# Kernel optimization log

Hardware: AMD Instinct MI355X
Metric: run time of the kernel (lower is better)

## Reference

```python
import jax, jax.numpy as jnp
from jax import lax
import numpy as np

D_MODEL = 2048
BATCH = 16
SEQ = 2048
DEPTH = 2

GRID_W = 64
Q_BLOCK = 128
ROPE_THETA = 10000.0
EPS = 1e-6

GQA_HEADS = 6
GQA_KV_HEADS = 2
GQA_HEAD_DIM = 128
GQA_WIDTH = GQA_HEADS * GQA_HEAD_DIM
GQA_KV_WIDTH = GQA_KV_HEADS * GQA_HEAD_DIM

MLA_HEADS = 4
MLA_Q_LORA = 512
MLA_KV_LORA = 256
MLA_NOPE_DIM = 128
MLA_ROPE_DIM = 64
MLA_V_DIM = 128
MLA_WIDTH = MLA_HEADS * MLA_V_DIM

SSD_HEADS = 12
SSD_HEAD_DIM = 64
SSD_GROUPS = 2
SSD_STATE = 128
SSD_CONV = 5
SSD_CHUNK = 128
SSD_INNER = SSD_HEADS * SSD_HEAD_DIM
SSD_CONV_DIM = SSD_INNER + 2 * SSD_GROUPS * SSD_STATE

MIX_WIDTH = GQA_WIDTH + MLA_WIDTH + SSD_INNER
IN_SPLITS = (GQA_WIDTH, GQA_KV_WIDTH, GQA_KV_WIDTH, MLA_Q_LORA, MLA_KV_LORA, MLA_ROPE_DIM, SSD_INNER, SSD_CONV_DIM, 2 * SSD_HEADS)
IN_COLS = GQA_WIDTH + 2 * GQA_KV_WIDTH + MLA_Q_LORA + MLA_KV_LORA + MLA_ROPE_DIM + SSD_INNER + SSD_CONV_DIM + 2 * SSD_HEADS

FFN_HIDDEN = -(-8 * D_MODEL // (3 * 256)) * 256


def rms_norm(x, g):
    xf = x.astype(jnp.float32)
    y = xf * lax.rsqrt(jnp.mean(xf * xf, axis=-1, keepdims=True) + EPS)
    return (y * g).astype(x.dtype)


def axial_rope_tables(seq_len, rot_dim, dtype):
    rows = seq_len // GRID_W
    row_idx = jnp.repeat(jnp.arange(rows), GRID_W).astype(jnp.float32)
    col_idx = jnp.tile(jnp.arange(GRID_W), rows).astype(jnp.float32)
    axis_dim = rot_dim // 2
    inv_freq = jnp.power(ROPE_THETA, -jnp.arange(0, axis_dim, 2, dtype=jnp.float32) / axis_dim)
    ang_r = row_idx[:, None] * inv_freq[None, :]
    ang_c = col_idx[:, None] * inv_freq[None, :]
    return (jnp.cos(ang_r).astype(dtype), jnp.sin(ang_r).astype(dtype),
            jnp.cos(ang_c).astype(dtype), jnp.sin(ang_c).astype(dtype))


def rotate(x, cos, sin):
    x1, x2 = jnp.split(x, 2, axis=-1)
    cos = cos[:, None, :]
    sin = sin[:, None, :]
    return jnp.concatenate([x1 * cos - x2 * sin, x1 * sin + x2 * cos], axis=-1)


def apply_axial_rope(x, tables):
    cos_r, sin_r, cos_c, sin_c = tables
    x_row, x_col = jnp.split(x, 2, axis=-1)
    return jnp.concatenate([rotate(x_row, cos_r, sin_r), rotate(x_col, cos_c, sin_c)], axis=-1)


def blocked_attention(q, k, v, scale):
    b, s, h, dk = q.shape
    hkv, dv = k.shape[2], v.shape[-1]
    rep = h // hkv
    nb = s // Q_BLOCK
    qb = q.reshape(b, nb, Q_BLOCK, hkv, rep, dk).transpose(1, 0, 2, 3, 4, 5)

    def attend(q_blk):
        logits = jnp.einsum('bqgrd,bsgd->bgrqs', q_blk, k).astype(jnp.float32) * scale
        probs = jax.nn.softmax(logits, axis=-1).astype(v.dtype)
        return jnp.einsum('bgrqs,bsgd->bqgrd', probs, v)

    out = lax.map(attend, qb)
    return out.transpose(1, 0, 2, 3, 4, 5).reshape(b, s, h * dv)


def segsum(a):
    t = a.shape[-1]
    a_rep = jnp.broadcast_to(a[..., :, None], a.shape + (t,))
    strict_lower = jnp.tril(jnp.ones((t, t), dtype=bool), k=-1)
    seg = jnp.cumsum(jnp.where(strict_lower, a_rep, 0.0), axis=-2)
    lower = jnp.tril(jnp.ones((t, t), dtype=bool))
    return jnp.where(lower, seg, -jnp.inf)


def ssd_chunked(x, dt, a_neg, bm, cm):
    b, s, h, p = x.shape
    g, n = bm.shape[2], bm.shape[3]
    e = h // g
    nc = s // SSD_CHUNK
    f32 = jnp.float32
    xd = (x.astype(f32) * dt[..., None]).reshape(b, nc, SSD_CHUNK, g, e, p)
    a = (dt * a_neg).reshape(b, nc, SSD_CHUNK, g, e).transpose(0, 3, 4, 1, 2)
    bc = bm.astype(f32).reshape(b, nc, SSD_CHUNK, g, n)
    cc = cm.astype(f32).reshape(b, nc, SSD_CHUNK, g, n)
    a_cs = jnp.cumsum(a, axis=-1)
    cb = jnp.einsum('bclgn,bcsgn->bgcls', cc, bc)
    w_diag = cb[:, :, None] * jnp.exp(segsum(a))
    y_diag = jnp.einsum('bgecls,bcsgep->bclgep', w_diag, xd)
    to_end = jnp.exp(a_cs[..., -1:] - a_cs).transpose(0, 3, 4, 1, 2)
    states = jnp.einsum('bclgn,bclgep->bcgepn', bc, xd * to_end[..., None])
    states = jnp.concatenate([jnp.zeros_like(states[:, :1]), states], axis=1)
    chunk_a = jnp.pad(a_cs[..., -1], ((0, 0), (0, 0), (0, 0), (1, 0)))
    chunk_decay = jnp.exp(segsum(chunk_a))
    states = jnp.einsum('bgezc,bcgepn->bzgepn', chunk_decay, states)[:, :-1]
    from_start = jnp.exp(a_cs).transpose(0, 3, 4, 1, 2)
    y_off = jnp.einsum('bclgn,bcgepn->bclgep', cc, states) * from_start[..., None]
    return (y_diag + y_off).reshape(b, s, h, p)


def depthwise_centred_conv(x, w):
    pad = SSD_CONV // 2
    return lax.conv_general_dilated(x, w[:, None, :], window_strides=(1,), padding=[(pad, pad)],
                                    dimension_numbers=('NWC', 'WIO', 'NWC'), feature_group_count=x.shape[-1])


def gqa_group(q, k, v, q_norm_g, k_norm_g, rope):
    b, s = q.shape[:2]
    q = q.reshape(b, s, GQA_HEADS, GQA_HEAD_DIM)
    k = k.reshape(b, s, GQA_KV_HEADS, GQA_HEAD_DIM)
    v = v.reshape(b, s, GQA_KV_HEADS, GQA_HEAD_DIM)
    q = apply_axial_rope(rms_norm(q, q_norm_g), rope)
    k = apply_axial_rope(rms_norm(k, k_norm_g), rope)
    return blocked_attention(q, k, v, GQA_HEAD_DIM ** -0.5)


def mla_group(c_q, c_kv, k_pe, q_norm_g, w_uq, kv_norm_g, w_ukv, rope):
    b, s = c_q.shape[:2]
    q = (rms_norm(c_q, q_norm_g) @ w_uq).reshape(b, s, MLA_HEADS, MLA_NOPE_DIM + MLA_ROPE_DIM)
    q_nope, q_pe = q[..., :MLA_NOPE_DIM], q[..., MLA_NOPE_DIM:]
    kv = (rms_norm(c_kv, kv_norm_g) @ w_ukv).reshape(b, s, MLA_HEADS, MLA_NOPE_DIM + MLA_V_DIM)
    k_nope, v = kv[..., :MLA_NOPE_DIM], kv[..., MLA_NOPE_DIM:]
    q_pe = apply_axial_rope(q_pe, rope)
    k_pe = apply_axial_rope(k_pe[:, :, None, :], rope)
    q = jnp.concatenate([q_nope, q_pe], axis=-1)
    k = jnp.concatenate([k_nope, jnp.broadcast_to(k_pe, (b, s, MLA_HEADS, MLA_ROPE_DIM))], axis=-1)
    return blocked_attention(q, k, v, (MLA_NOPE_DIM + MLA_ROPE_DIM) ** -0.5)


def ssd_group(z, xbc, dt_raw, conv_w, conv_b, dt_bias, a_log, d_skip, norm_g):
    b, s = z.shape[:2]
    xbc = jax.nn.silu(depthwise_centred_conv(xbc, conv_w) + conv_b)
    xs, bm, cm = jnp.split(xbc, [SSD_INNER, SSD_INNER + SSD_GROUPS * SSD_STATE], axis=-1)
    xs = xs.reshape(b, s, SSD_HEADS, SSD_HEAD_DIM)
    bm = bm.reshape(b, s, SSD_GROUPS, SSD_STATE)
    cm = cm.reshape(b, s, SSD_GROUPS, SSD_STATE)
    dt = jax.nn.softplus(dt_raw.reshape(b, s, 2, SSD_HEADS).astype(jnp.float32) + dt_bias)
    a_neg = -jnp.exp(a_log.astype(jnp.float32))
    y_fwd = ssd_chunked(xs, dt[:, :, 0], a_neg[0], bm, cm)
    flip = lambda t: jnp.flip(t, axis=1)
    y_bwd = flip(ssd_chunked(flip(xs), flip(dt[:, :, 1]), a_neg[1], flip(bm), flip(cm)))
    y = y_fwd + y_bwd + xs * d_skip[:, None]
    y = y.reshape(b, s, SSD_INNER) * jax.nn.silu(z)
    y = rms_norm(y.reshape(b, s, SSD_GROUPS, SSD_INNER // SSD_GROUPS), norm_g.reshape(SSD_GROUPS, -1))
    return y.reshape(b, s, SSD_INNER)


def hybrid_mixer(h, w_in, q_norm_g, k_norm_g, mla_q_norm_g, w_uq, mla_kv_norm_g, w_ukv,
                 conv_w, conv_b, dt_bias, a_log, d_skip, ssd_norm_g, w_out, rope_a, rope_b):
    proj = h @ w_in
    idx = np.cumsum(IN_SPLITS)[:-1].tolist()
    q_a, k_a, v_a, cq_b, ckv_b, kpe_b, z_c, xbc_c, dt_c = jnp.split(proj, idx, axis=-1)
    o_a = gqa_group(q_a, k_a, v_a, q_norm_g, k_norm_g, rope_a)
    o_b = mla_group(cq_b, ckv_b, kpe_b, mla_q_norm_g, w_uq, mla_kv_norm_g, w_ukv, rope_b)
    o_c = ssd_group(z_c, xbc_c, dt_c, conv_w, conv_b, dt_bias, a_log, d_skip, ssd_norm_g)
    o = jnp.concatenate([o_a.astype(h.dtype), o_b.astype(h.dtype), o_c.astype(h.dtype)], axis=-1)
    return o @ w_out


def swiglu_ffn(h, w_gate_up, w_down):
    gate, up = jnp.split(h @ w_gate_up, 2, axis=-1)
    return (jax.nn.silu(gate) * up) @ w_down


def setup_inputs(seed: int = 0) -> dict:
    key = jax.random.key(seed)
    ks = iter(jax.random.split(key, 32))
    f32 = jnp.float32
    D, L = D_MODEL, DEPTH

    def nrm(shape, std):
        return std * jax.random.normal(next(ks), shape, f32)

    def gain(shape):
        return 1.0 + nrm(shape, 0.02)

    dt_init = jnp.exp(jax.random.uniform(next(ks), (L, 2, SSD_HEADS), f32, np.log(1e-3), np.log(1e-1)))
    dt_bias = dt_init + jnp.log(-jnp.expm1(-dt_init))
    a_log = jnp.log(jax.random.uniform(next(ks), (L, 2, SSD_HEADS), f32, 1.0, 16.0))
    return {
        'x': nrm((BATCH, SEQ, D), 1.0),
        'c': nrm((BATCH, D), 1.0),
        'w_ada': nrm((L, D, 6 * D), 0.5 * D ** -0.5),
        'b_ada': nrm((L, 6 * D), 0.01),
        'norm1_g': gain((L, D)),
        'norm2_g': gain((L, D)),
        'w_in': nrm((L, D, IN_COLS), D ** -0.5),
        'q_norm_g': gain((L, GQA_HEAD_DIM)),
        'k_norm_g': gain((L, GQA_HEAD_DIM)),
        'mla_q_norm_g': gain((L, MLA_Q_LORA)),
        'w_uq': nrm((L, MLA_Q_LORA, MLA_HEADS * (MLA_NOPE_DIM + MLA_ROPE_DIM)), MLA_Q_LORA ** -0.5),
        'mla_kv_norm_g': gain((L, MLA_KV_LORA)),
        'w_ukv': nrm((L, MLA_KV_LORA, MLA_HEADS * (MLA_NOPE_DIM + MLA_V_DIM)), MLA_KV_LORA ** -0.5),
        'conv_w': nrm((L, SSD_CONV, SSD_CONV_DIM), SSD_CONV ** -0.5),
        'conv_b': nrm((L, SSD_CONV_DIM), 0.01),
        'dt_bias': dt_bias,
        'a_log': a_log,
        'd_skip': gain((L, SSD_HEADS)),
        'ssd_norm_g': gain((L, SSD_INNER)),
        'w_out': nrm((L, MIX_WIDTH, D), MIX_WIDTH ** -0.5),
        'w_gate_up': nrm((L, D, 2 * FFN_HIDDEN), D ** -0.5),
        'w_down': nrm((L, FFN_HIDDEN, D), FFN_HIDDEN ** -0.5),
        'final_norm_g': gain((D,)),
    }


def reference(x, c, w_ada, b_ada, norm1_g, norm2_g, w_in, q_norm_g, k_norm_g, mla_q_norm_g, w_uq,
              mla_kv_norm_g, w_ukv, conv_w, conv_b, dt_bias, a_log, d_skip, ssd_norm_g, w_out,
              w_gate_up, w_down, final_norm_g):
    seq_len = x.shape[1]
    rope_a = axial_rope_tables(seq_len, GQA_HEAD_DIM, x.dtype)
    rope_b = axial_rope_tables(seq_len, MLA_ROPE_DIM, x.dtype)
    c_act = jax.nn.silu(c)
    for l in range(DEPTH):
        mod = c_act @ w_ada[l] + b_ada[l]
        shift1, scale1, gate1, shift2, scale2, gate2 = [m[:, None, :] for m in jnp.split(mod, 6, axis=-1)]
        h = rms_norm(x, norm1_g[l]) * (1 + scale1) + shift1
        mix = hybrid_mixer(h, w_in[l], q_norm_g[l], k_norm_g[l], mla_q_norm_g[l], w_uq[l], mla_kv_norm_g[l],
                           w_ukv[l], conv_w[l], conv_b[l], dt_bias[l], a_log[l], d_skip[l], ssd_norm_g[l],
                           w_out[l], rope_a, rope_b)
        x = x + gate1 * mix
        h = rms_norm(x, norm2_g[l]) * (1 + scale2) + shift2
# ... rest of the reference not shown
```

## Files before the change

### kernel.hip

```cpp
#include <hip/hip_runtime.h>
#include <hip/hip_cooperative_groups.h>
#include <cstdio>
#include <cstdint>
namespace cg = cooperative_groups;

#define LAS __attribute__((address_space(3)))
typedef unsigned short bf16_t;
typedef short bf16x8 __attribute__((ext_vector_type(8)));
typedef short s16x4 __attribute__((ext_vector_type(4)));
typedef float f32x2 __attribute__((ext_vector_type(2)));
typedef float f32x4 __attribute__((ext_vector_type(4)));
typedef float f32x16 __attribute__((ext_vector_type(16)));
typedef unsigned u32x2 __attribute__((ext_vector_type(2)));
typedef unsigned u32x4 __attribute__((ext_vector_type(4)));

constexpr int NB = 16, S = 2048, D = 2048, T = NB * S, DEPTH = 2;
constexpr int INC = 4184, INP = 4352;
constexpr int FF = 5632;
constexpr int C_QA = 0, C_KA = 768, C_VA = 1024, C_CQ = 1280, C_CKV = 1792, C_KPE = 2048, C_Z = 2112, C_XBC = 2880, C_DT = 4160;
constexpr float EPS = 1e-6f;
constexpr int MODW = 6 * D;

constexpr size_t al256(size_t x) { return (x + 255) / 256 * 256; }
constexpr size_t WS_CTL = 0;
// ... 371 lines not shown
        RESC(alB); __syncthreads();
        SBAR(); qkt<DK>(pA0, pA1, K_lds, qr, r32, hi);
        finishSM(pB0, pB1, alB, l_reg, pa0, pa1, pa2, pa3); SBAR();
        if (SDEPTH == 1 || j + 3 < NT) SLOAD(SE, (j + 1 + SDEPTH) * KVBLK); SBAR();
        pv_d0(o, vb0 + (int)SHM_V, pa0, pa1, pa2, pa3); partialSM<DK>(pA0, pA1, m_reg, mnA, alA);
        __syncthreads(); SWAIT(); SWRITE(1, SO);
        RESC(alA); __syncthreads();
    }
    SBAR(); qkt<DK>(pB0, pB1, K_lds + SHM_K, qr, r32, hi);
    finishSM(pA0, pA1, alA, l_reg, pa0, pa1, pa2, pa3); SBAR();
    pv_d0(o, vb0, pa0, pa1, pa2, pa3); partialSM<DK>(pB0, pB1, m_reg, mnB, alB);
    __syncthreads(); RESC(alB);
    finishSM(pB0, pB1, alB, l_reg, pa0, pa1, pa2, pa3); SBAR();
    pv_d0(o, vb0 + (int)SHM_V, pa0, pa1, pa2, pa3);
    if (hi == 0) li_l[r32] = l_reg; asm volatile("s_waitcnt lgkmcnt(0)" ::: "memory");
    float rli[16];
#pragma unroll
    for (int r = 0; r < 16; ++r) rli[r] = __builtin_amdgcn_rcpf(li_l[crow(r, hi)]);
    bf16_t* Ow = Ob + (long)(wid * QBLK) * LDO;
#pragma unroll
    for (int r = 0; r < 16; ++r) { int orow = crow(r, hi);
#pragma unroll
        for (int d0 = 0; d0 < 4; ++d0) Ow[(long)orow * LDO + d0 * 32 + r32] = f2bf(o[d0][r] * rli[r]); }
#undef SLOAD
#undef SWRITE
#undef SWAIT
#undef RESC
}

template <int DK, int LDQ, int LDK, int LDV, int LDO>
__device__ __forceinline__ void attn_simple_body(const bf16_t* __restrict__ Qb, const bf16_t* __restrict__ Kh, const bf16_t* __restrict__ Vh,
                                                 bf16_t* __restrict__ Ob, int seq, char* lds) {
    using C = Cfg<DK>;
    constexpr int SHM_V = C::SHM_V, SHM_K = C::SHM_K, NKC = C::NKC, ND0 = C::ND0;
    const int tid = opaque_tid(), wid = tid >> 6, lane = tid & 63, r32 = lane & 31, hi = lane >> 5;
    char* V_lds = lds; char* K_lds = lds + 2 * SHM_V;
    float* ws = (float*)(lds + 2 * SHM_V + 2 * SHM_K) + wid * 64; float* li_l = ws; float* al_l = ws + 32;
    float m_reg = -1e30f, l_reg = 0; f32x16 o[4] = {}; bf16x8 qr[ND0];
    const bf16_t* Qw = Qb + (long)(wid * QBLK + r32) * LDQ + hi * 8;
#pragma unroll
    for (int d0 = 0; d0 < ND0; ++d0) qr[d0] = *reinterpret_cast<const bf16x8*>(Qw + d0 * 16);
    const int sr = tid >> 4, sc = (tid & 15) * 8, vst0 = v_st(sr, sc), vst1 = v_st(32 + sr, sc);
    const int vb0 = (int)(uintptr_t)V_lds + v_rd_base(lane);
    bf16x8 vs0, vs1, ks[NKC];
#define SLOAD1(k0) do { vs0 = *reinterpret_cast<const bf16x8*>(&Vh[(long)((k0) + sr) * LDV + sc]); vs1 = *reinterpret_cast<const bf16x8*>(&Vh[(long)((k0) + 32 + sr) * LDV + sc]); \
    _Pragma("unroll") for (int c_ = 0; c_ < NKC; ++c_) { const int id_ = tid + 512 * c_, kr_ = id_ / (DK / 8), kc_ = id_ % (DK / 8); ks[c_] = *reinterpret_cast<const bf16x8*>(&Kh[(long)((k0) + kr_) * LDK + kc_ * 8]); } } while (0)
#define SWRITE1(b) do { *(bf16x8*)(V_lds + (b) * SHM_V + vst0) = vs0; *(bf16x8*)(V_lds + (b) * SHM_V + vst1) = vs1; \
    _Pragma("unroll") for (int c_ = 0; c_ < NKC; ++c_) { const int id_ = tid + 512 * c_, kr_ = id_ / (DK / 8), kc_ = id_ % (DK / 8); *(bf16x8*)(K_lds + (b) * SHM_K + kswz<DK>(kr_, kc_ * 16)) = ks[c_]; } } while (0)
    f32x16 pA0, pA1; float mnA, alA; bf16x8 pa0, pa1, pa2, pa3; const int NT = seq / KVBLK;
    SLOAD1(0); asm volatile("s_waitcnt vmcnt(0)" ::: "memory"); SWRITE1(0); __syncthreads();
    for (int j = 0; j < NT; ++j) {
        const int cb = j & 1;
        if (j + 1 < NT) SLOAD1((j + 1) * KVBLK);
        SBAR(); qkt<DK>(pA0, pA1, K_lds + cb * SHM_K, qr, r32, hi);
        partialSM<DK>(pA0, pA1, m_reg, mnA, alA);
        if (__any(alA < 1.f)) { if (hi == 0) al_l[r32] = alA; asm volatile("s_waitcnt lgkmcnt(0)" ::: "memory");
#pragma unroll
            for (int d = 0; d < 4; ++d)
#pragma unroll
                for (int r = 0; r < 16; ++r) o[d][r] *= al_l[crow(r, hi)]; }
        finishSM(pA0, pA1, alA, l_reg, pa0, pa1, pa2, pa3); SBAR();
        pv_d0(o, vb0 + cb * SHM_V, pa0, pa1, pa2, pa3);
        if (j + 1 < NT) { SWRITE1(cb ^ 1); }
        __syncthreads();
    }
    if (hi == 0) li_l[r32] = l_reg; asm volatile("s_waitcnt lgkmcnt(0)" ::: "memory");
    float rli[16];
#pragma unroll
    for (int r = 0; r < 16; ++r) rli[r] = __builtin_amdgcn_rcpf(li_l[crow(r, hi)]);
    bf16_t* Ow = Ob + (long)(wid * QBLK) * LDO;
#pragma unroll
    for (int r = 0; r < 16; ++r) { int orow = crow(r, hi);
#pragma unroll
        for (int d0 = 0; d0 < 4; ++d0) Ow[(long)orow * LDO + d0 * 32 + r32] = f2bf(o[d0][r] * rli[r]); }
#undef SLOAD1
#undef SWRITE1
}
}

__device__ __forceinline__ void transpose_item(const float* W, int K, int N, int NPAD, bf16_t* WT, int mode, LAS float* scr, int item, int) {
    const int lane = opaque_tid() & 63;
    const int nblk = NPAD / 32, kb = item / nblk, nb = item % nblk, k0 = 64 * kb, n0 = 32 * nb;
    const int ncol = n0 + (lane & 31); const bool okc = ncol < N;
#pragma unroll 8
    for (int i = 0; i < 32; ++i) { const int kk = 2 * i + (lane >> 5); scr[kk * 33 + (lane & 31)] = okc ? W[(size_t)(k0 + kk) * N + ncol] : 0.f; }
    LDS_WAIT(); asm volatile("" ::: "memory");
    const int c = lane & 7;
#pragma unroll
    for (int j = 0; j < 4; ++j) { const int n = (lane >> 3) + 8 * j; const LAS float* s = scr + (8 * c) * 33 + n;
        u32x4 o; o.x = cvt_pk_bf16(s[0 * 33], s[1 * 33]); o.y = cvt_pk_bf16(s[2 * 33], s[3 * 33]); o.z = cvt_pk_bf16(s[4 * 33], s[5 * 33]); o.w = cvt_pk_bf16(s[6 * 33], s[7 * 33]);
        int nn = n0 + n, drow = nn;
        if (mode == 1) { drow = (nn < FF) ? ((nn >> 7) * 256 + (nn & 127)) : (((nn - FF) >> 7) * 256 + 128 + ((nn - FF) & 127)); }
        *(u32x4*)(WT + (size_t)drow * K + k0 + 8 * c) = o; }
    LDS_WAIT(); asm volatile("" ::: "memory");
}

__device__ __forceinline__ void mod_item(const Params& p, int item, LAS float* ldsf, int) {
    const int tid = opaque_tid();
    const int l = item / 192, col0 = (item % 192) * 64, wave = tid >> 6, lane = tid & 63;
    const float* cin = p.in[1]; const float* wada = p.in[2] + (size_t)l * D * MODW; const float* bada = p.in[3] + (size_t)l * MODW;
    float* mod = (float*)(p.ws + WS_MOD) + (size_t)l * NB * MODW;
    __syncthreads();
    for (int i = 0; i < 64; ++i) { const int idx = tid + 512 * i, b = idx >> 11, k = idx & 2047; ldsf[k * 16 + b] = silu_f(cin[idx]); }
    __syncthreads();
    float acc[16];
#pragma unroll
    for (int b = 0; b < 16; ++b) acc[b] = 0.f;
    const float* wp = wada + (size_t)(wave * 256) * MODW + col0 + lane;
    for (int k = 0; k < 256; ++k) {
        const float wv = wp[(size_t)k * MODW];
        const LAS f32x4* sp = (const LAS f32x4*)(ldsf + (wave * 256 + k) * 16);
#pragma unroll
        for (int q = 0; q < 4; ++q) { const f32x4 s4 = sp[q];
#pragma unroll
            for (int j = 0; j < 4; ++j) acc[q * 4 + j] = fmaf(s4[j], wv, acc[q * 4 + j]); }
    }
    __syncthreads();
#pragma unroll
    for (int b = 0; b < 16; ++b) ldsf[(wave * 16 + b) * 64 + lane] = acc[b];
    __syncthreads();
#pragma unroll
    for (int q = 0; q < 2; ++q) { const int o = tid + 512 * q, b = o >> 6, cl = o & 63; float s = 0.f;
#pragma unroll
        for (int w = 0; w < 8; ++w) s += ldsf[(w * 16 + b) * 64 + cl];
        mod[(size_t)b * MODW + col0 + cl] = s + bada[col0 + cl]; }
    __syncthreads();
}

__device__ __forceinline__ void norm_mod_phase(const float* x, const float* g, const float* modl, int shift_off, int scale_off, bf16_t* outp, int gw, int NGW, int) {
    const int lane = opaque_tid() & 63; gw = opaque_s(gw);
    for (int row = gw; row < T; row += NGW) {
        const int b = row >> 11;
        const f32x4* xr = (const f32x4*)(x + (size_t)row * D) + lane;
        f32x4 v[8]; float ss = 0.f;
#pragma unroll
        for (int j = 0; j < 8; ++j) { v[j] = xr[64 * j]; ss += (v[j][0] * v[j][0] + v[j][1] * v[j][1]) + (v[j][2] * v[j][2] + v[j][3] * v[j][3]); }
        ss = wave_sum(ss);
        const float rstd = rsqrtf(ss * (1.f / D) + EPS);
        const float* mb = modl + (size_t)b * MODW;
#pragma unroll
        for (int j = 0; j < 8; ++j) { const int c = (lane + 64 * j) * 4;
            const f32x4 g4 = *(const f32x4*)(g + c), sc4 = *(const f32x4*)(mb + scale_off + c), sh4 = *(const f32x4*)(mb + shift_off + c);
            const f32x4 y = (v[j] * rstd) * g4 * (sc4 + 1.f) + sh4;
            u32x2 w; w.x = cvt_pk_bf16(y[0], y[1]); w.y = cvt_pk_bf16(y[2], y[3]);
            *(u32x2*)(outp + (size_t)row * D + c) = w; }
    }
}

__device__ __forceinline__ void prep_phase(const Params& p, int layer, int gw, int NGW, int) {
    const int lane = opaque_tid() & 63; gw = opaque_s(gw);
    bf16_t* proj = (bf16_t*)(p.ws + WS_PROJ);
    bf16_t* KB = (bf16_t*)(p.ws + WS_KB); bf16_t* XBC = (bf16_t*)(p.ws + WS_XBC); float* DT = (float*)(p.ws + WS_DT);
    const float* tab = (const float*)(p.ws + WS_TAB);
    const float* tAc = tab, *tAs = tab + 2048, *tBc = tab + 4096, *tBs = tab + 4096 + 1024;
    const float* qg = p.in[7] + layer * 128; const float* kg = p.in[8] + layer * 128;
    const float* cqg = p.in[9] + layer * 512; const float* ckvg = p.in[11] + layer * 256;
    const float* convw = p.in[13] + (size_t)layer * 5 * 1280; const float* convb = p.in[14] + layer * 1280;
    const float* dtbias = p.in[15] + layer * 24;
    for (int row = gw; row < T; row += NGW) {
        const int s = row & (S - 1), ri = s >> 6, ci = s & 63;
        bf16_t* pr = proj + (size_t)row * INP;
        {
            const int e = lane + (lane & 32), axis = lane >> 5, fi = lane & 31, idx = axis ? ci : ri;
            const float cs = tAc[idx * 32 + fi], sn = tAs[idx * 32 + fi];
#pragma unroll
            for (int hh = 0; hh < 8; ++hh) {
                bf16_t* base = pr + 128 * hh;
                float x1 = bf2f(base[e]), x2 = bf2f(base[e + 32]);
                const float ss = wave_sum(x1 * x1 + x2 * x2);
                const float r = rsqrtf(ss * (1.f / 128.f) + EPS);
                const float* gg = hh < 6 ? qg : kg;
                x1 = x1 * r * gg[e]; x2 = x2 * r * gg[e + 32];
                base[e] = f2bf(x1 * cs - x2 * sn); base[e + 32] = f2bf(x1 * sn + x2 * cs);
            }
        }
        {
            bf16_t* base = pr + C_CQ + lane * 8;
            const bf16x8 v = *(const bf16x8*)base; float f[8]; float ss = 0.f;
#pragma unroll
            for (int j = 0; j < 8; ++j) { f[j] = bfs2f(v[j]); ss += f[j] * f[j]; }
            ss = wave_sum(ss); const float r = rsqrtf(ss * (1.f / 512.f) + EPS);
            const f32x4 g0 = *(const f32x4*)(cqg + lane * 8), g1 = *(const f32x4*)(cqg + lane * 8 + 4);
            u32x4 w; w.x = cvt_pk_bf16(f[0] * r * g0[0], f[1] * r * g0[1]); w.y = cvt_pk_bf16(f[2] * r * g0[2], f[3] * r * g0[3]);
            w.z = cvt_pk_bf16(f[4] * r * g1[0], f[5] * r * g1[1]); w.w = cvt_pk_bf16(f[6] * r * g1[2], f[7] * r * g1[3]);
            *(u32x4*)base = w;
        }
        {
            bf16_t* base = pr + C_CKV + lane * 4;
            const s16x4 v = *(const s16x4*)base; float f[4]; float ss = 0.f;
#pragma unroll
            for (int j = 0; j < 4; ++j) { f[j] = bfs2f(v[j]); ss += f[j] * f[j]; }
            ss = wave_sum(ss); const float r = rsqrtf(ss * (1.f / 256.f) + EPS);
            const f32x4 g0 = *(const f32x4*)(ckvg + lane * 4);
            u32x2 w; w.x = cvt_pk_bf16(f[0] * r * g0[0], f[1] * r * g0[1]); w.y = cvt_pk_bf16(f[2] * r * g0[2], f[3] * r * g0[3]);
            *(u32x2*)base = w;
        }
        if (lane < 32) {
            const int axis = lane >> 4, fi = lane & 15, e = fi + 32 * axis, idx = axis ? ci : ri;
            const float cs = tBc[idx * 16 + fi], sn = tBs[idx * 16 + fi];
            const float x1 = bf2f(pr[C_KPE + e]), x2 = bf2f(pr[C_KPE + e + 16]);
            const bf16_t o1 = f2bf(x1 * cs - x2 * sn), o2 = f2bf(x1 * sn + x2 * cs);
            bf16_t* kb = KB + (size_t)row * 768 + 128 + e;
#pragma unroll
            for (int hd = 0; hd < 4; ++hd) { kb[hd * 192] = o1; kb[hd * 192 + 16] = o2; }
        }
        {
#pragma unroll
            for (int j = 0; j < 5; ++j) {
                const int c = (j * 64 + lane) * 4;
                f32x4 a = *(const f32x4*)(convb + c);
#pragma unroll
                for (int k = 0; k < 5; ++k) {
                    const int s2 = s + k - 2;
                    if (s2 >= 0 && s2 < S) {
                        const s16x4 v = *(const s16x4*)(proj + (size_t)(row + k - 2) * INP + C_XBC + c);
                        const f32x4 w = *(const f32x4*)(convw + k * 1280 + c);
#pragma unroll
                        for (int q = 0; q < 4; ++q) a[q] = fmaf(w[q], bfs2f(v[q]), a[q]);
                    }
                }
                u32x2 o; o.x = cvt_pk_bf16(silu_f(a[0]), silu_f(a[1])); o.y = cvt_pk_bf16(silu_f(a[2]), silu_f(a[3]));
                *(u32x2*)(XBC + (size_t)row * 1280 + c) = o;
            }
        }
        if (lane < 24) {
            const float v = bf2f(pr[C_DT + lane]) + dtbias[lane];
            DT[(size_t)row * 24 + lane] = v > 20.f ? v : log1pf(expf(v));
        }
    }
}

__device__ __forceinline__ void ssd_item(const bf16_t* XBC, const float* DT, float* Y, float a_neg, int b, int dir, int h, LAS unsigned char* lds, int) {
    const int tid = opaque_tid();
    LAS float* Bs = (LAS float*)lds;
    LAS float* Cs = Bs + 4096;
    LAS float* Xs = Cs + 4096;
    LAS float* Ys = Xs + 2048;
    LAS float* dAs = Ys + 2048;
    LAS float* dts = dAs + 32;
    const int g = h / 6, pp = tid >> 3, nq = tid & 7, srow = tid >> 4, sc = tid & 15;
    const size_t rowbase = (size_t)b * S;
    float hst[16];
#pragma unroll
    for (int j = 0; j < 16; ++j) hst[j] = 0.f;
    bf16x8 rB, rC; s16x4 rX; float rdt = 0.f;
#define SSD_LOAD(blk) do { const int i_ = (blk) * 32 + srow, t_ = dir ? (S - 1 - i_) : i_; const bf16_t* rp_ = XBC + (rowbase + t_) * 1280; \
        rB = *(const bf16x8*)(rp_ + 768 + g * 128 + sc * 8); rC = *(const bf16x8*)(rp_ + 1024 + g * 128 + sc * 8); rX = *(const s16x4*)(rp_ + h * 64 + sc * 4); \
        if (tid < 32) { const int i2_ = (blk) * 32 + tid, t2_ = dir ? (S - 1 - i2_) : i2_; rdt = DT[(rowbase + t2_) * 24 + dir * 12 + h]; } } while (0)
#define SSD_STORE() do { f32x4 b0_, b1_, c0_, c1_, x_; \
        _Pragma("unroll") for (int k_ = 0; k_ < 4; ++k_) { b0_[k_] = bfs2f(rB[k_]); b1_[k_] = bfs2f(rB[4 + k_]); c0_[k_] = bfs2f(rC[k_]); c1_[k_] = bfs2f(rC[4 + k_]); x_[k_] = bfs2f(rX[k_]); } \
        *(LAS f32x4*)(Bs + srow * 128 + sc * 8) = b0_; *(LAS f32x4*)(Bs + srow * 128 + sc * 8 + 4) = b1_; \
        *(LAS f32x4*)(Cs + srow * 128 + sc * 8) = c0_; *(LAS f32x4*)(Cs + srow * 128 + sc * 8 + 4) = c1_; \
        *(LAS f32x4*)(Xs + srow * 64 + sc * 4) = x_; \
        if (tid < 32) { dts[tid] = rdt; dAs[tid] = expf(rdt * a_neg); } } while (0)
    SSD_LOAD(0); SSD_STORE(); __syncthreads();
    for (int blk = 0; blk < S / 32; ++blk) {
        if (blk + 1 < S / 32) SSD_LOAD(blk + 1);
        for (int i = 0; i < 32; ++i) {
            const float dAt = dAs[i], xdt = Xs[i * 64 + pp] * dts[i];
            float acc = 0.f;
#pragma unroll
            for (int j = 0; j < 4; ++j) {
                const f32x4 bv = *(const LAS f32x4*)(Bs + i * 128 + 32 * j + 4 * nq), cv = *(const LAS f32x4*)(Cs + i * 128 + 32 * j + 4 * nq);
#pragma unroll
                for (int k = 0; k < 4; ++k) { hst[4 * j + k] = fmaf(hst[4 * j + k], dAt, xdt * bv[k]); acc = fmaf(cv[k], hst[4 * j + k], acc); }
            }
            acc += __shfl_xor(acc, 1); acc += __shfl_xor(acc, 2); acc += __shfl_xor(acc, 4);
            if (nq == 0) Ys[i * 64 + pp] = acc;
        }
        __syncthreads();
        { const int i_ = blk * 32 + srow, t_ = dir ? (S - 1 - i_) : i_;
          *(f32x4*)(Y + (rowbase + t_) * 768 + h * 64 + sc * 4) = *(const LAS f32x4*)(Ys + srow * 64 + sc * 4); }
        if (blk + 1 < S / 32) SSD_STORE();
        __syncthreads();
    }
#undef SSD_LOAD
#undef SSD_STORE
}

__device__ __forceinline__ void combine_phase(const Params& p, int layer, int gw, int NGW, int) {
    const int lane = opaque_tid() & 63; gw = opaque_s(gw);
    const bf16_t* proj = (const bf16_t*)(p.ws + WS_PROJ); const bf16_t* XBC = (const bf16_t*)(p.ws + WS_XBC);
    const float* YF = (const float*)(p.ws + WS_YF); const float* YB = (const float*)(p.ws + WS_YB);
    bf16_t* ACT = (bf16_t*)(p.ws + WS_ACT);
    const float* dskip = p.in[17] + layer * 12; const float* ng = p.in[18] + layer * 768;
    for (int row = gw; row < T; row += NGW) {
        f32x4 y[3]; float ss0 = 0.f, ss1 = 0.f;
#pragma unroll
        for (int j = 0; j < 3; ++j) {
            const int c = j * 256 + lane * 4;
            const f32x4 a = *(const f32x4*)(YF + (size_t)row * 768 + c), bq = *(const f32x4*)(YB + (size_t)row * 768 + c);
            const s16x4 xv = *(const s16x4*)(XBC + (size_t)row * 1280 + c), zv = *(const s16x4*)(proj + (size_t)row * INP + C_Z + c);
            const float dsk = dskip[c >> 6];
            float q = 0.f;
#pragma unroll
            for (int k = 0; k < 4; ++k) { const float v = (a[k] + bq[k] + bfs2f(xv[k]) * dsk) * silu_f(bfs2f(zv[k])); y[j][k] = v; q += v * v; }
            if (c < 384) ss0 += q; else ss1 += q;
        }
        ss0 = wave_sum(ss0); ss1 = wave_sum(ss1);
        const float r0 = rsqrtf(ss0 * (1.f / 384.f) + EPS), r1 = rsqrtf(ss1 * (1.f / 384.f) + EPS);
#pragma unroll
        for (int j = 0; j < 3; ++j) {
            const int c = j * 256 + lane * 4; const float r = c < 384 ? r0 : r1;
            const f32x4 g4 = *(const f32x4*)(ng + c);
            u32x2 w; w.x = cvt_pk_bf16(y[j][0] * r * g4[0], y[j][1] * r * g4[1]); w.y = cvt_pk_bf16(y[j][2] * r * g4[2], y[j][3] * r * g4[3]);
            *(u32x2*)(ACT + (size_t)row * D + 1280 + c) = w;
        }
    }
}

#ifndef PH_MASK
#define PH_MASK 0xffff
#endif
#ifndef MLA_SD
#define MLA_SD 1
#endif
constexpr int N_SSD = NB * 2 * 12, N_MLA = NB * 4 * 8, N_GQA = NB * 6 * 8, N_MIX = N_SSD + N_MLA + N_GQA;

__global__ void __launch_bounds__(512, 2) fwd_megakernel(Params p) {
    extern __shared__ __attribute__((aligned(16))) unsigned char smem[];
    cg::grid_group grid = cg::this_grid();
    LAS unsigned char* lds = (LAS unsigned char*)smem;
    volatile LAS unsigned* MISC = (volatile LAS unsigned*)(lds + MISC_OFF);
    const int wave = __builtin_amdgcn_readfirstlane(threadIdx.x >> 6);
    const int G = gridDim.x, bx = blockIdx.x;
    const int gw = bx * 8 + wave, NGW = G * 8;
    unsigned char* ws = p.ws;
    unsigned* ctl = (unsigned*)(ws + WS_CTL);
    float* modall = (float*)(ws + WS_MOD);
    float* tab = (float*)(ws + WS_TAB);
    bf16_t* ACT = (bf16_t*)(ws + WS_ACT); bf16_t* PROJ = (bf16_t*)(ws + WS_PROJ);
    bf16_t* QB = (bf16_t*)(ws + WS_QB); bf16_t* KB = (bf16_t*)(ws + WS_KB); bf16_t* VB = (bf16_t*)(ws + WS_VB);
    bf16_t* XBC = (bf16_t*)(ws + WS_XBC); float* DT = (float*)(ws + WS_DT); float* YF = (float*)(ws + WS_YF); float* YB = (float*)(ws + WS_YB);
    bf16_t* HID = (bf16_t*)(ws + WS_HID);

    {
        for (int it = bx; it < DEPTH * 192; it += G) mod_item(p, it, (LAS float*)lds, 0);
        __syncthreads();
        { const int gt = bx * 512 + opaque_tid();
          if (gt < 2048) { const int idx = gt >> 5, i = gt & 31; const float inv = powf(10000.f, -(float)(2 * i) / 64.f); const float ang = (float)idx * inv; tab[gt] = cosf(ang); tab[2048 + gt] = sinf(ang); }
          else if (gt < 3072) { const int q = gt - 2048, idx = q >> 4, i = q & 15; const float inv = powf(10000.f, -(float)(2 * i) / 32.f); const float ang = (float)idx * inv; tab[4096 + q] = cosf(ang); tab[4096 + 1024 + q] = sinf(ang); } }
        LAS float* scr = (LAS float*)(lds + wave * 16384);
        constexpr int I_IN = (D / 64) * (INP / 32), I_UQ = (512 / 64) * (768 / 32), I_UKV = (256 / 64) * (1024 / 32), I_OUT = (D / 64) * (D / 32), I_GU = (D / 64) * (2 * FF / 32), I_DN = (FF / 64) * (D / 32);
        constexpr int I_LAYER = I_IN + I_UQ + I_UKV + I_OUT + I_GU + I_DN;
        for (int it = gw; it < DEPTH * I_LAYER; it += NGW) {
            const int l = it / I_LAYER; int r = it % I_LAYER;
            unsigned char* wl = ws + WS_W + (size_t)l * W_LAYER;
            if (r < I_IN) { transpose_item(p.in[6] + (size_t)l * D * INC, D, INC, INP, (bf16_t*)(wl + W_IN), 0, scr, r, 0); continue; } r -= I_IN;
            if (r < I_UQ) { transpose_item(p.in[10] + (size_t)l * 512 * 768, 512, 768, 768, (bf16_t*)(wl + W_UQ), 0, scr, r, 0); continue; } r -= I_UQ;
            if (r < I_UKV) { transpose_item(p.in[12] + (size_t)l * 256 * 1024, 256, 1024, 1024, (bf16_t*)(wl + W_UKV), 0, scr, r, 0); continue; } r -= I_UKV;
            if (r < I_OUT) { transpose_item(p.in[19] + (size_t)l * D * D, D, D, D, (bf16_t*)(wl + W_OUT), 0, scr, r, 0); continue; } r -= I_OUT;
            if (r < I_GU) { transpose_item(p.in[20] + (size_t)l * D * 2 * FF, D, 2 * FF, 2 * FF, (bf16_t*)(wl + W_GU), 1, scr, r, 0); continue; } r -= I_GU;
            transpose_item(p.in[21] + (size_t)l * FF * D, FF, D, D, (bf16_t*)(wl + W_DN), 0, scr, r, 0);
        }
    }
    grid.sync();

    for (int layer = 0; layer < DEPTH; ++layer) {
        const unsigned char* wl = ws + WS_W + (size_t)layer * W_LAYER;
        const float* modl = modall + (size_t)layer * NB * MODW;
        const float* xin = layer == 0 ? p.in[0] : p.out;
        norm_mod_phase(xin, p.in[4] + layer * D, modl, 0, D, ACT, gw, NGW, 0);
        grid.sync();
        #if PH_MASK & (1<<2)
        { pg8::Gemm g{ACT, (const bf16_t*)(wl + W_IN), T, INP, D, D}; pg8::StaticOrder so; so.init(T, INP, G, bx);
          pg8::EpiProj E{PROJ}; pg8::gemm_phase<pg8::EpiProj>(lds, g, so, E); }

#endif
        grid.sync();
        prep_phase(p, layer, gw, NGW, 0);
        grid.sync();
        #if PH_MASK & (1<<4)
        { pg8::Gemm g{PROJ + C_CQ, (const bf16_t*)(wl + W_UQ), T, 768, 512, INP}; pg8::StaticOrder so; so.init(T, 768, G, bx);
          pg8::EpiUq E{QB, tab + 4096, tab + 4096 + 1024}; pg8::gemm_phase<pg8::EpiUq>(lds, g, so, E); }

#endif
        #if PH_MASK & (1<<5)
        { pg8::Gemm g{PROJ + C_CKV, (const bf16_t*)(wl + W_UKV), T, 1024, 256, INP}; pg8::StaticOrder so; so.init(T, 1024, G, bx);
          pg8::EpiUkv E{KB, VB}; pg8::gemm_phase<pg8::EpiUkv>(lds, g, so, E); }

#endif
        grid.sync();
        {
            const float* alog = p.in[16] + layer * 24;
            for (;;) {
                __syncthreads();
                if (opaque_tid() == 0) MISC[0] = atomicAdd(ctl + 16 + layer, 1u);
                __syncthreads();
                const int it = (int)MISC[0];
                if (it >= N_MIX) break;
                if (it < N_SSD) {
                    const int h = it % 12, dir = (it / 12) & 1, b = it / 24;
#ifndef NO_SSD
                    ssd_item(XBC, DT, dir ? YB : YF, -expf(alog[dir * 12 + h]), b, dir, h, lds, 0);
#endif
                } else if (it < N_SSD + N_MLA) {
                    const int i = it - N_SSD, qb = i & 7, h = (i >> 3) & 3, b = i >> 5;
                    const size_t r0 = (size_t)b * S;
#ifndef NO_MLA
                    att::attn_simple_body<192, 768, 768, 512, D>(QB + (r0 + qb * 256) * 768 + h * 192, KB + r0 * 768 + h * 192, VB + r0 * 512 + h * 128,
                                                                ACT + (r0 + qb * 256) * D + 768 + h * 128, S, (char*)smem);
#endif
                } else {
                    const int i = it - N_SSD - N_MLA, qb = i & 7, h = (i >> 3) % 6, b = i / 48;
                    const size_t r0 = (size_t)b * S;
#ifndef NO_GQA
                    att::attn_dense_body<128, INP, INP, INP, D, 2>(PROJ + (r0 + qb * 256) * INP + C_QA + h * 128, PROJ + r0 * INP + C_KA + (h / 3) * 128, PROJ + r0 * INP + C_VA + (h / 3) * 128,
                                                                ACT + (r0 + qb * 256) * D + h * 128, S, (char*)smem);
#endif
                }
            }
        }
        grid.sync();
        combine_phase(p, layer, gw, NGW, 0);
        grid.sync();
        #if PH_MASK & (1<<7)
        { pg8::Gemm g{ACT, (const bf16_t*)(wl + W_OUT), T, D, D, D}; pg8::StaticOrder so; so.init(T, D, G, bx);
          pg8::EpiResid E{xin, p.out, modl + 2 * D}; pg8::gemm_phase<pg8::EpiResid>(lds, g, so, E); }

#endif
        grid.sync();
        norm_mod_phase(p.out, p.in[5] + layer * D, modl, 3 * D, 4 * D, ACT, gw, NGW, 0);
        grid.sync();
        #if PH_MASK & (1<<9)
        { pg8::Gemm g{ACT, (const bf16_t*)(wl + W_GU), T, 2 * FF, D, D}; pg8::StaticOrder so; so.init(T, 2 * FF, G, bx);
          pg8::EpiSwiglu E{HID}; pg8::gemm_phase<pg8::EpiSwiglu>(lds, g, so, E); }

#endif
        grid.sync();
        #if PH_MASK & (1<<10)
        { pg8::Gemm g{HID, (const bf16_t*)(wl + W_DN), T, D, FF, FF}; pg8::StaticOrder so; so.init(T, D, G, bx);
          pg8::EpiResid E{p.out, p.out, modl + 5 * D}; pg8::gemm_phase<pg8::EpiResid>(lds, g, so, E); }

#endif
        grid.sync();
    }
    {
        const float* fg = p.in[22]; const int lane = opaque_tid() & 63; const int gw2 = opaque_s(gw);
        for (int row = gw2; row < T; row += NGW) {
            f32x4* xr = (f32x4*)(p.out + (size_t)row * D) + lane;
            f32x4 v[8]; float ss = 0.f;
#pragma unroll
            for (int j = 0; j < 8; ++j) { v[j] = xr[64 * j]; ss += (v[j][0] * v[j][0] + v[j][1] * v[j][1]) + (v[j][2] * v[j][2] + v[j][3] * v[j][3]); }
            ss = wave_sum(ss);
            const float rstd = rsqrtf(ss * (1.f / D) + EPS);
#pragma unroll
            for (int j = 0; j < 8; ++j) { const f32x4 g4 = *(const f32x4*)(fg + (lane + 64 * j) * 4); xr[64 * j] = (v[j] * rstd) * g4; }
        }
    }
}

extern "C" void kernel_launch(void* const* d_in, const int* in_sizes, int n_in, void* d_out, int out_size, void* d_ws, size_t ws_size, hipStream_t stream) {
    static int grid_blocks = 0;
    if (grid_blocks == 0) {
        if (n_in != 23 || in_sizes[0] != T * D || out_size != T * D || ws_size < WS_END) {
            fprintf(stderr, "kernel_launch: shape/workspace mismatch: n_in %d in0 %d out %d ws %zu (need %zu); nothing launched\n", n_in, n_in > 0 ? in_sizes[0] : -1, out_size, ws_size, (size_t)WS_END);
            grid_blocks = -1; return; }
        int dev = 0, cus = 0, per_cu = 0;
        hipGetDevice(&dev);
        hipDeviceGetAttribute(&cus, hipDeviceAttributeMultiprocessorCount, dev);
        if (hipFuncSetAttribute((const void*)fwd_megakernel, hipFuncAttributeMaxDynamicSharedMemorySize, LDS_BYTES) != hipSuccess) { fprintf(stderr, "kernel_launch: hipFuncSetAttribute failed\n"); grid_blocks = -1; return; }
        if (hipOccupancyMaxActiveBlocksPerMultiprocessor(&per_cu, (const void*)fwd_megakernel, 512, LDS_BYTES) != hipSuccess || per_cu < 1) { fprintf(stderr, "kernel_launch: occupancy query failed (%d)\n", per_cu); (void)hipGetLastError(); per_cu = 1; }
        grid_blocks = cus * per_cu;
        fprintf(stderr, "kernel_launch: grid %d (cus %d x %d), ws need %zu of %zu\n", grid_blocks, cus, per_cu, (size_t)WS_END, ws_size);
    }
    if (grid_blocks < 0) return;
    if (hipMemsetAsync((char*)d_ws + WS_CTL, 0, 4096, stream) != hipSuccess) { fprintf(stderr, "kernel_launch: memset failed\n"); return; }
    Params p{};
    for (int i = 0; i < 23; ++i) p.in[i] = (const float*)d_in[i];
    p.out = (float*)d_out; p.ws = (unsigned char*)d_ws;
    void* args[] = {&p};
    hipError_t e = hipLaunchCooperativeKernel((const void*)fwd_megakernel, dim3(grid_blocks), dim3(512), args, LDS_BYTES, stream);
    if (e != hipSuccess) fprintf(stderr, "kernel_launch: cooperative launch failed: %s (grid %d)\n", hipGetErrorString(e), grid_blocks);
}
```

Before: 10.89 ms.

## Replace scalar SSD scan with chunked MFMA-based SSD and batch ada-weight loads

Replaces the per-token scalar SSD recurrence with a chunked Mamba-2 SSD formulation. Each 128-token chunk computes the intra-chunk causal term as masked C·Bᵀ times X using bf16 MFMA, and carries the inter-chunk state through MFMA updates held in LDS. This is meant to cut the serial FMA-bound scan cost, in exchange for bf16 rounding of the state and intermediates. It also batches 16 nontemporal weight loads per step in the modulation GEMV and fully unrolls the transpose load loop. The EXP_* macros that duplicate phases are timing probes and are off by default.

```diff
diff --git a/kernel.hip b/kernel.hip
--- a/kernel.hip
+++ b/kernel.hip
@@ -477,7 +477,7 @@
     const int lane = opaque_tid() & 63;
     const int nblk = NPAD / 32, kb = item / nblk, nb = item % nblk, k0 = 64 * kb, n0 = 32 * nb;
     const int ncol = n0 + (lane & 31); const bool okc = ncol < N;
-#pragma unroll 8
+#pragma unroll
     for (int i = 0; i < 32; ++i) { const int kk = 2 * i + (lane >> 5); scr[kk * 33 + (lane & 31)] = okc ? W[(size_t)(k0 + kk) * N + ncol] : 0.f; }
     LDS_WAIT(); asm volatile("" ::: "memory");
     const int c = lane & 7;
@@ -502,13 +502,18 @@
 #pragma unroll
     for (int b = 0; b < 16; ++b) acc[b] = 0.f;
     const float* wp = wada + (size_t)(wave * 256) * MODW + col0 + lane;
-    for (int k = 0; k < 256; ++k) {
-        const float wv = wp[(size_t)k * MODW];
-        const LAS f32x4* sp = (const LAS f32x4*)(ldsf + (wave * 256 + k) * 16);
-#pragma unroll
-        for (int q = 0; q < 4; ++q) { const f32x4 s4 = sp[q];
-#pragma unroll
-            for (int j = 0; j < 4; ++j) acc[q * 4 + j] = fmaf(s4[j], wv, acc[q * 4 + j]); }
+    for (int k0 = 0; k0 < 256; k0 += 16) {
+        float wv[16];
+#pragma unroll
+        for (int u = 0; u < 16; ++u) wv[u] = __builtin_nontemporal_load(wp + (size_t)(k0 + u) * MODW);
+#pragma unroll
+        for (int u = 0; u < 16; ++u) {
+            const LAS f32x4* sp = (const LAS f32x4*)(ldsf + (wave * 256 + k0 + u) * 16);
+#pragma unroll
+            for (int q = 0; q < 4; ++q) { const f32x4 s4 = sp[q];
+#pragma unroll
+                for (int j = 0; j < 4; ++j) acc[q * 4 + j] = fmaf(s4[j], wv[u], acc[q * 4 + j]); }
+        }
     }
     __syncthreads();
 #pragma unroll
@@ -673,6 +678,120 @@
 #undef SSD_STORE
 }
 
+
+namespace ssdm {
+using namespace att;
+__device__ __forceinline__ int v_st_e(int k, int c) { const int kk = (k & ~0xC) | ((k & 4) << 1) | ((k & 8) >> 1); return ((kk >> 3) * 4 + (c >> 5)) * 512 + ((kk & 7) * 32 + (c & 31)) * 2; }
+__device__ __forceinline__ void upd_one(f32x16& acc, int vbA, int vbB) {
+    const s16x4 al0 = tr_read<v_rd_off(0, 0, 0)>(vbA), ah0 = tr_read<v_rd_off(0, 0, 1)>(vbA), al1 = tr_read<v_rd_off(0, 1, 0)>(vbA), ah1 = tr_read<v_rd_off(0, 1, 1)>(vbA);
+    const s16x4 al2 = tr_read<v_rd_off(0, 2, 0)>(vbA), ah2 = tr_read<v_rd_off(0, 2, 1)>(vbA), al3 = tr_read<v_rd_off(0, 3, 0)>(vbA), ah3 = tr_read<v_rd_off(0, 3, 1)>(vbA);
+    const s16x4 bl0 = tr_read<v_rd_off(0, 0, 0)>(vbB), bh0 = tr_read<v_rd_off(0, 0, 1)>(vbB), bl1 = tr_read<v_rd_off(0, 1, 0)>(vbB), bh1 = tr_read<v_rd_off(0, 1, 1)>(vbB);
+    const s16x4 bl2 = tr_read<v_rd_off(0, 2, 0)>(vbB), bh2 = tr_read<v_rd_off(0, 2, 1)>(vbB), bl3 = tr_read<v_rd_off(0, 3, 0)>(vbB), bh3 = tr_read<v_rd_off(0, 3, 1)>(vbB);
+    asm volatile("s_waitcnt lgkmcnt(0)" ::: "memory"); SBAR();
+#define PK(L, H) (bf16x8){L[0], L[1], L[2], L[3], H[0], H[1], H[2], H[3]}
+    acc = __builtin_amdgcn_mfma_f32_32x32x16_bf16(PK(al0, ah0), PK(bl0, bh0), acc, 0, 0, 0);
+    acc = __builtin_amdgcn_mfma_f32_32x32x16_bf16(PK(al1, ah1), PK(bl1, bh1), acc, 0, 0, 0);
+    acc = __builtin_amdgcn_mfma_f32_32x32x16_bf16(PK(al2, ah2), PK(bl2, bh2), acc, 0, 0, 0);
+    acc = __builtin_amdgcn_mfma_f32_32x32x16_bf16(PK(al3, ah3), PK(bl3, bh3), acc, 0, 0, 0);
+#undef PK
+}
+__device__ __forceinline__ void ssd_item(const bf16_t* XBC, const float* DT, float* Y, float a_neg, int b, int dir, int h, char* shm) {
+    const int tid = opaque_tid(), wid = tid >> 6, lane = tid & 63, r32 = lane & 31, hi = lane >> 5;
+    const int rb = wid & 3, ph = wid >> 2, g = h / 6;
+    char* Kimg = shm; char* BV = shm + 32768; char* XI = shm + 65536; char* SI = shm + 98304;
+    float* acs_l = (float*)(shm + MISC_OFF + 256); float* dts_l = acs_l + 128;
+    const int vbB = (int)(uintptr_t)BV + v_rd_base(lane), vbX = (int)(uintptr_t)XI + v_rd_base(lane), vbS = (int)(uintptr_t)SI + v_rd_base(lane);
+    const size_t rowbase = (size_t)b * S;
+#define TOK(i) (dir ? (S - 1 - (i)) : (i))
+#pragma unroll
+    for (int i = 0; i < 4; ++i) *(u32x4*)(SI + (tid + 512 * i) * 16) = (u32x4){0u, 0u, 0u, 0u};
+    f32x16 Sacc = {};
+    bf16x8 rB[4], rX[2]; float rdt = 0.f;
+    const int srow = tid >> 2, scq = tid & 3;
+#define SSDM_LOAD(c) do { \
+        _Pragma("unroll") for (int i_ = 0; i_ < 4; ++i_) { const int id_ = tid + 512 * i_, row_ = id_ >> 4, c8_ = id_ & 15; \
+            rB[i_] = *(const bf16x8*)(XBC + (rowbase + TOK((c) * 128 + row_)) * 1280 + 768 + g * 128 + c8_ * 8); } \
+        { const bf16_t* xp_ = XBC + (rowbase + TOK((c) * 128 + srow)) * 1280 + h * 64 + scq * 16; rX[0] = *(const bf16x8*)xp_; rX[1] = *(const bf16x8*)(xp_ + 8); } \
+        if (tid < 128) rdt = DT[(rowbase + TOK((c) * 128 + tid)) * 24 + dir * 12 + h]; } while (0)
+    SSDM_LOAD(0);
+    for (int c = 0; c < S / 128; ++c) {
+        bf16x8 qr[8];
+        { const bf16_t* cp = XBC + (rowbase + TOK(c * 128 + 32 * rb + r32)) * 1280 + 1024 + g * 128 + hi * 8;
+#pragma unroll
+          for (int d0 = 0; d0 < 8; ++d0) qr[d0] = *(const bf16x8*)(cp + d0 * 16); }
+#pragma unroll
+        for (int i = 0; i < 4; ++i) { const int id = tid + 512 * i, row = id >> 4, c8 = id & 15, tt = row >> 6, k = row & 63;
+            *(bf16x8*)(Kimg + tt * 16384 + kswz<128>(k, c8 * 16)) = rB[i]; *(bf16x8*)(BV + tt * 16384 + v_st(k, c8 * 8)) = rB[i]; }
+        if (tid < 128) dts_l[tid] = rdt;
+        __syncthreads();
+        int ln = lane; asm volatile("" : "+v"(ln));
+        float x_lo = dts_l[ln] * a_neg, x_hi = dts_l[64 + ln] * a_neg;
+#pragma unroll
+        for (int o = 1; o < 64; o <<= 1) { const int ad = (ln - o) << 2;
+            const float v0 = __int_as_float(__builtin_amdgcn_ds_bpermute(ad, __float_as_int(x_lo))), v1 = __int_as_float(__builtin_amdgcn_ds_bpermute(ad, __float_as_int(x_hi)));
+            if (ln >= o) { x_lo += v0; x_hi += v1; } }
+        x_hi += __int_as_float(__builtin_amdgcn_readlane(__float_as_int(x_lo), 63));
+        const float acs_last = __int_as_float(__builtin_amdgcn_readlane(__float_as_int(x_hi), 63));
+        if (wid == 0) { acs_l[ln] = x_lo; acs_l[64 + ln] = x_hi; }
+        { const int sl = ((ln >> 2) + 16 * wid) & 63;
+          const float as_lo = __int_as_float(__builtin_amdgcn_ds_bpermute(sl << 2, __float_as_int(x_lo))), as_hi = __int_as_float(__builtin_amdgcn_ds_bpermute(sl << 2, __float_as_int(x_hi)));
+          const float acs_s = (srow < 64) ? as_lo : as_hi;
+          const float dt_s = dts_l[srow], e_s = dt_s * __expf(acs_last - acs_s);
+          const int tt = srow >> 6, k = srow & 63;
+#pragma unroll
+          for (int hf = 0; hf < 2; ++hf) { float f[8];
+#pragma unroll
+              for (int j = 0; j < 8; ++j) f[j] = bfs2f(rX[hf][j]);
+              u32x4 wd, we;
+              wd.x = cvt_pk_bf16(f[0] * dt_s, f[1] * dt_s); wd.y = cvt_pk_bf16(f[2] * dt_s, f[3] * dt_s); wd.z = cvt_pk_bf16(f[4] * dt_s, f[5] * dt_s); wd.w = cvt_pk_bf16(f[6] * dt_s, f[7] * dt_s);
+              we.x = cvt_pk_bf16(f[0] * e_s, f[1] * e_s); we.y = cvt_pk_bf16(f[2] * e_s, f[3] * e_s); we.z = cvt_pk_bf16(f[4] * e_s, f[5] * e_s); we.w = cvt_pk_bf16(f[6] * e_s, f[7] * e_s);
+              const int cc = scq * 16 + hf * 8;
+              *(u32x4*)(XI + tt * 16384 + v_st(k, cc)) = wd; *(u32x4*)(XI + tt * 16384 + v_st(k, cc + 64)) = we; } }
+        if (c + 1 < S / 128) SSDM_LOAD(c + 1);
+        __syncthreads();
+        f32x16 o_off = {}, o_diag = {};
+        pv_one<0>(o_off, vbS + ph * 512, qr[0], qr[1], qr[2], qr[3]);
+        pv_one<0>(o_off, vbS + ph * 512 + 16384, qr[4], qr[5], qr[6], qr[7]);
+        const float acs_row = acs_l[32 * rb + r32];
+        for (int jt = 0; jt <= (rb >> 1); ++jt) {
+            f32x16 p0, p1;
+            qkt<128>(p0, p1, Kimg + jt * 16384, qr, r32, hi);
+            const int lrow = 32 * rb + r32;
+#pragma unroll
+            for (int r = 0; r < 16; ++r) {
+                const int s0 = 64 * jt + crow(r, hi), s1 = s0 + 32;
+                const float m0 = __expf(acs_row - acs_l[s0]), m1 = __expf(acs_row - acs_l[s1]);
+                p0[r] = (s0 <= lrow) ? p0[r] * m0 : 0.f; p1[r] = (s1 <= lrow) ? p1[r] * m1 : 0.f;
+            }
+            bf16x8 pa0, pa1, pa2, pa3;
+#define PK4(P, BASE, OUT) do { unsigned a0 = cvtpk(P[BASE + 0], P[BASE + 1]), a1 = cvtpk(P[BASE + 2], P[BASE + 3]);   \
+    unsigned b0 = cvtpk(P[BASE + 4], P[BASE + 5]), b1 = cvtpk(P[BASE + 6], P[BASE + 7]);                              \
+    auto r0 = __builtin_amdgcn_permlane32_swap(a0, b0, false, false); auto r1 = __builtin_amdgcn_permlane32_swap(a1, b1, false, false); \
+    u32x4 w = {r0[0], r1[0], r0[1], r1[1]}; OUT = *reinterpret_cast<bf16x8*>(&w); } while (0)
+            PK4(p0, 0, pa0); PK4(p0, 8, pa1); PK4(p1, 0, pa2); PK4(p1, 8, pa3);
+#undef PK4
+            pv_one<0>(o_diag, vbX + ph * 512 + jt * 16384, pa0, pa1, pa2, pa3);
+        }
+#pragma unroll
+        for (int r = 0; r < 16; ++r) { const int row = 32 * rb + crow(r, hi);
+            Y[(rowbase + TOK(c * 128 + row)) * 768 + h * 64 + 32 * ph + r32] = o_diag[r] + o_off[r] * __expf(acs_l[row]); }
+        { const float eA = __expf(acs_last);
+#pragma unroll
+          for (int r = 0; r < 16; ++r) Sacc[r] *= eA;
+          upd_one(Sacc, vbB + rb * 512, vbX + (2 + ph) * 512);
+          upd_one(Sacc, vbB + rb * 512 + 16384, vbX + (2 + ph) * 512 + 16384); }
+        __syncthreads();
+        if (c + 1 < S / 128) {
+#pragma unroll
+            for (int r = 0; r < 16; ++r) { const int n = 32 * rb + crow(r, hi);
+                *(bf16_t*)(SI + (n >> 6) * 16384 + v_st_e(n & 63, 32 * ph + r32)) = f2bf(Sacc[r]); }
+        }
+    }
+#undef SSDM_LOAD
+#undef TOK
+}
+}
+
 __device__ __forceinline__ void combine_phase(const Params& p, int layer, int gw, int NGW, int) {
     const int lane = opaque_tid() & 63; gw = opaque_s(gw);
     const bf16_t* proj = (const bf16_t*)(p.ws + WS_PROJ); const bf16_t* XBC = (const bf16_t*)(p.ws + WS_XBC);
@@ -704,6 +823,15 @@
     }
 }
 
+#ifndef EXP_SSD2
+#define EXP_SSD2 0
+#endif
+#ifndef EXP_ELT2
+#define EXP_ELT2 0
+#endif
+#ifndef EXP_GU2
+#define EXP_GU2 0
+#endif
 #ifndef PH_MASK
 #define PH_MASK 0xffff
 #endif
@@ -756,6 +884,7 @@
         const float* modl = modall + (size_t)layer * NB * MODW;
         const float* xin = layer == 0 ? p.in[0] : p.out;
         norm_mod_phase(xin, p.in[4] + layer * D, modl, 0, D, ACT, gw, NGW, 0);
+        if (EXP_ELT2) norm_mod_phase(xin, p.in[4] + layer * D, modl, 0, D, ACT, gw, NGW, 0);
         grid.sync();
         #if PH_MASK & (1<<2)
         { pg8::Gemm g{ACT, (const bf16_t*)(wl + W_IN), T, INP, D, D}; pg8::StaticOrder so; so.init(T, INP, G, bx);
@@ -782,12 +911,13 @@
                 __syncthreads();
                 if (opaque_tid() == 0) MISC[0] = atomicAdd(ctl + 16 + layer, 1u);
                 __syncthreads();
-                const int it = (int)MISC[0];
-                if (it >= N_MIX) break;
+                int it = (int)MISC[0];
+                if (it >= N_MIX + (EXP_SSD2 ? N_SSD : 0)) break;
+                if (EXP_SSD2 && it >= N_MIX) it -= N_MIX;
                 if (it < N_SSD) {
                     const int h = it % 12, dir = (it / 12) & 1, b = it / 24;
 #ifndef NO_SSD
-                    ssd_item(XBC, DT, dir ? YB : YF, -expf(alog[dir * 12 + h]), b, dir, h, lds, 0);
+                    ssdm::ssd_item(XBC, DT, dir ? YB : YF, -expf(alog[dir * 12 + h]), b, dir, h, (char*)smem);
 #endif
                 } else if (it < N_SSD + N_MLA) {
                     const int i = it - N_SSD, qb = i & 7, h = (i >> 3) & 3, b = i >> 5;
@@ -808,6 +938,7 @@
         }
         grid.sync();
         combine_phase(p, layer, gw, NGW, 0);
+        if (EXP_ELT2) combine_phase(p, layer, gw, NGW, 0);
         grid.sync();
         #if PH_MASK & (1<<7)
         { pg8::Gemm g{ACT, (const bf16_t*)(wl + W_OUT), T, D, D, D}; pg8::StaticOrder so; so.init(T, D, G, bx);
@@ -816,10 +947,12 @@
 #endif
         grid.sync();
         norm_mod_phase(p.out, p.in[5] + layer * D, modl, 3 * D, 4 * D, ACT, gw, NGW, 0);
+        if (EXP_ELT2) norm_mod_phase(p.out, p.in[5] + layer * D, modl, 3 * D, 4 * D, ACT, gw, NGW, 0);
         grid.sync();
         #if PH_MASK & (1<<9)
         { pg8::Gemm g{ACT, (const bf16_t*)(wl + W_GU), T, 2 * FF, D, D}; pg8::StaticOrder so; so.init(T, 2 * FF, G, bx);
-          pg8::EpiSwiglu E{HID}; pg8::gemm_phase<pg8::EpiSwiglu>(lds, g, so, E); }
+          pg8::EpiSwiglu E{HID}; pg8::gemm_phase<pg8::EpiSwiglu>(lds, g, so, E);
+          if (EXP_GU2) pg8::gemm_phase<pg8::EpiSwiglu>(lds, g, so, E); }
 
 #endif
         grid.sync();
```

Result: faster. 8.740 ms (-19.8%).
